# Optimization experiments

Hardware: AMD Instinct MI355X
Metric: run time of the kernel (lower is better)

The kernel has to match this reference:

```python
"""Hybrid diffusion / flow-matching backbone: one inference step serving two request groups with shared weights.

Trunk (DEPTH = 4 layers, interleaved mixers, layer i uses mixer i % 2):
  every layer = macaron half-step SwiGLU FFN -> token mixer -> macaron half-step SwiGLU FFN,
  each sub-layer wrapped in sandwich RMSNorm (pre + post) with adaLN shift/scale/gate from SiLU(cond) @ W_mod[i] + b_mod[i]
  (cond = c for latent tokens, learned c_ctx for context tokens).
  mixer 0 (layers 0, 2): FNet-style real part of the 2-D DFT over (positions, group channels) for 8 channel groups
                         after one input projection, then an output projection; context and latent are separate sequences.
  mixer 1 (layers 1, 3): 16-head attention with one combined q/k/v projection. Context queries attend densely to all
                         context keys (no position). Latent queries attend, in one softmax, to their clamped
                         min(8, ROWS) x 16 grid neighbourhood (keys gathered per query grid row, learned per-head 2-D
                         relative-position bias) plus all context keys (no bias).

Inputs:
  x_prompt (BATCH, SEQ, D_MODEL)          context tokens of new requests (group i)
  x_sample (DEC_BATCH, DEC_SEQ, D_MODEL)  noisy latent grid tokens (group ii), row = t // GRID_W, col = t % GRID_W
  cache_k, cache_v (DEC_BATCH, N_NA_LAYERS, N_HEADS, PAST_LEN, HEAD_DIM)  cached context keys / values of the
                                          attention layers (layers 1, 3) for group (ii)
  c (DEC_BATCH, D_MODEL) conditioning vectors; c_ctx (D_MODEL,) learned context modulation vector; then weights.

Output tuple (y_prompt, y_sample, new_cache_k, new_cache_v):
  y_prompt    (BATCH, SEQ, D_MODEL)
  y_sample    (DEC_BATCH, DEC_SEQ, D_MODEL)
  new_cache_k (BATCH, N_NA_LAYERS, N_HEADS, SEQ, HEAD_DIM)
  new_cache_v (BATCH, N_NA_LAYERS, N_HEADS, SEQ, HEAD_DIM)
"""
import jax, jax.numpy as jnp
from jax import lax

D_MODEL = 1024
BATCH = 16
SEQ = 256
DEPTH = 4
DEC_BATCH = 2
DEC_SEQ = 4096
PAST_LEN = 256

GRID_W = 64
N_MIXERS = 2
N_FOURIER_LAYERS = (DEPTH + 1) // 2
N_NA_LAYERS = DEPTH // 2
N_HEADS = 16
HEAD_DIM = D_MODEL // N_HEADS
N_FOURIER_GROUPS = 8
FOURIER_GROUP_DIM = D_MODEL // N_FOURIER_GROUPS
WIN_ROWS_MAX = 8
WIN_COLS = 16
D_FF = 2816
N_MOD = 9
RMS_EPS = 1e-6


def _rmsnorm(x, g):
    x32 = x.astype(jnp.float32)
    y = x32 * lax.rsqrt(jnp.mean(x32 * x32, axis=-1, keepdims=True) + RMS_EPS)
    return (y * g.astype(jnp.float32)).astype(x.dtype)


def _modulation(cond, w_mod, b_mod):
    m = jax.nn.silu(cond) @ w_mod + b_mod
    return m.reshape(cond.shape[0], N_MOD, D_MODEL)


def _modulated_prenorm(x, g, m, k):
    return _rmsnorm(x, g) * (1 + m[:, 3 * k + 1, None]) + m[:, 3 * k, None]


def _swiglu(h, w1, w2):
    gate, up = jnp.split(h @ w1, 2, axis=-1)
    return (jax.nn.silu(gate) * up) @ w2


def _half_ffn(x, m, k, g_pre, g_post, w1, w2):
    h = _modulated_prenorm(x, g_pre, m, k)
    return x + 0.5 * m[:, 3 * k + 2, None] * _rmsnorm(_swiglu(h, w1, w2), g_post)


def _fourier_mix(h, w_in, w_out):
    b, s, _ = h.shape
    u = (h @ w_in).reshape(b, s, N_FOURIER_GROUPS, FOURIER_GROUP_DIM)
    f = jnp.fft.fft2(u.astype(jnp.float32), axes=(1, 3), norm="ortho").real
    return f.astype(h.dtype).reshape(b, s, D_MODEL) @ w_out


def _split_heads(t):
    b, s, _ = t.shape
    return t.reshape(b, s, N_HEADS, HEAD_DIM).transpose(0, 2, 1, 3)


def _merge_heads(t):
    b, h, s, dh = t.shape
    return t.transpose(0, 2, 1, 3).reshape(b, s, h * dh)


def _qkv(h, w_qkv):
    q, k, v = jnp.split(h @ w_qkv, 3, axis=-1)
    return _split_heads(q) * (HEAD_DIM ** -0.5), _split_heads(k), _split_heads(v)


def _context_attention(q, k, v):
    s = jnp.einsum('bhqd,bhkd->bhqk', q, k).astype(jnp.float32)
    p = jax.nn.softmax(s, axis=-1).astype(v.dtype)
    return jnp.einsum('bhqk,bhkd->bhqd', p, v)


def _neighbourhood_attention(q, k, v, k_ctx, v_ctx, rpb, rows):
    b, h, s, dh = q.shape
    kh = min(WIN_ROWS_MAX, rows)
    qg = q.reshape(b, h, rows, GRID_W, dh)
    kg = k.reshape(b, h, rows, GRID_W, dh)
    vg = v.reshape(b, h, rows, GRID_W, dh)
    cols = jnp.arange(GRID_W)
    col_start = jnp.clip(cols - WIN_COLS // 2, 0, GRID_W - WIN_COLS)
    col_idx = col_start[:, None] + jnp.arange(WIN_COLS)[None, :]
    col_off = col_idx - cols[:, None] + (WIN_COLS - 1)
    n_loc = kh * WIN_COLS

    def row_block(r):
        rs = jnp.clip(r - kh // 2, 0, rows - kh)
        q_r = lax.dynamic_index_in_dim(qg, r, axis=2, keepdims=False)
        k_rows = lax.dynamic_slice_in_dim(kg, rs, kh, axis=2)
        v_rows = lax.dynamic_slice_in_dim(vg, rs, kh, axis=2)
        k_win = jnp.take(k_rows, col_idx, axis=3)
        v_win = jnp.take(v_rows, col_idx, axis=3)
        bias_rows = lax.dynamic_slice_in_dim(rpb, rs - r + (WIN_ROWS_MAX - 1), kh, axis=1)
        bias = jnp.take(bias_rows, col_off, axis=2).transpose(0, 2, 1, 3)
        s_loc = jnp.einsum('bhwd,bhiwjd->bhwij', q_r, k_win).astype(jnp.float32) + bias[None].astype(jnp.float32)
        s_ctx = jnp.einsum('bhwd,bhpd->bhwp', q_r, k_ctx).astype(jnp.float32)
        logits = jnp.concatenate([s_loc.reshape(b, h, GRID_W, n_loc), s_ctx], axis=-1)
        p = jax.nn.softmax(logits, axis=-1).astype(v.dtype)
        p_loc = p[..., :n_loc].reshape(b, h, GRID_W, kh, WIN_COLS)
        p_ctx = p[..., n_loc:]
        return (jnp.einsum('bhwij,bhiwjd->bhwd', p_loc, v_win)
                + jnp.einsum('bhwp,bhpd->bhwd', p_ctx, v_ctx))

    o = lax.map(row_block, jnp.arange(rows))
    return o.transpose(1, 0, 3, 2, 4).reshape(b, s, h * dh)


def setup_inputs(seed: int = 0) -> dict:
    key = jax.random.key(seed)
    ks = jax.random.split(key, 18)
    f32 = jnp.float32

    def nrm(k, shape, scale):
        return jax.random.normal(k, shape, f32) * scale

    return {
        "x_prompt": nrm(ks[0], (BATCH, SEQ, D_MODEL), 1.0),
        "x_sample": nrm(ks[1], (DEC_BATCH, DEC_SEQ, D_MODEL), 1.0),
        "cache_k": nrm(ks[2], (DEC_BATCH, N_NA_LAYERS, N_HEADS, PAST_LEN, HEAD_DIM), 1.0),
        "cache_v": nrm(ks[3], (DEC_BATCH, N_NA_LAYERS, N_HEADS, PAST_LEN, HEAD_DIM), 1.0),
        "c": nrm(ks[4], (DEC_BATCH, D_MODEL), 1.0),
        "c_ctx": nrm(ks[5], (D_MODEL,), 1.0),
        "w_mod": nrm(ks[6], (DEPTH, D_MODEL, N_MOD * D_MODEL), 0.5 * D_MODEL ** -0.5),
        "b_mod": nrm(ks[7], (DEPTH, N_MOD * D_MODEL), 0.01),
        "norm_pre": 1.0 + nrm(ks[8], (DEPTH, 3, D_MODEL), 0.02),
        "norm_post": 1.0 + nrm(ks[9], (DEPTH, 3, D_MODEL), 0.02),
        "ffn_w1": nrm(ks[10], (DEPTH, 2, D_MODEL, 2 * D_FF), D_MODEL ** -0.5),
        "ffn_w2": nrm(ks[11], (DEPTH, 2, D_FF, D_MODEL), D_FF ** -0.5),
        "four_w_in": nrm(ks[12], (N_FOURIER_LAYERS, D_MODEL, D_MODEL), D_MODEL ** -0.5),
        "four_w_out": nrm(ks[13], (N_FOURIER_LAYERS, D_MODEL, D_MODEL), D_MODEL ** -0.5),
        "na_w_qkv": nrm(ks[14], (N_NA_LAYERS, D_MODEL, 3 * D_MODEL), D_MODEL ** -0.5),
        "na_w_out": nrm(ks[15], (N_NA_LAYERS, D_MODEL, D_MODEL), D_MODEL ** -0.5),
        "na_rpb": nrm(ks[16], (N_NA_LAYERS, N_HEADS, 2 * WIN_ROWS_MAX - 1, 2 * WIN_COLS - 1), 0.02),
    }


def reference(x_prompt, x_sample, cache_k, cache_v, c, c_ctx, w_mod, b_mod, norm_pre, norm_post,
              ffn_w1, ffn_w2, four_w_in, four_w_out, na_w_qkv, na_w_out, na_rpb):
    rows = x_sample.shape[1] // GRID_W
    xp = x_prompt
    xs = x_sample
    new_k = []
    new_v = []
    for i in range(DEPTH):
        m_ctx = _modulation(c_ctx[None, :], w_mod[i], b_mod[i])
        m_lat = _modulation(c, w_mod[i], b_mod[i])
        xp = _half_ffn(xp, m_ctx, 0, norm_pre[i, 0], norm_post[i, 0], ffn_w1[i, 0], ffn_w2[i, 0])
        xs = _half_ffn(xs, m_lat, 0, norm_pre[i, 0], norm_post[i, 0], ffn_w1[i, 0], ffn_w2[i, 0])
        hp = _modulated_prenorm(xp, norm_pre[i, 1], m_ctx, 1)
        hs = _modulated_prenorm(xs, norm_pre[i, 1], m_lat, 1)
        j = i // N_MIXERS
        if i % N_MIXERS == 0:
            yp = _fourier_mix(hp, four_w_in[j], four_w_out[j])
            ys = _fourier_mix(hs, four_w_in[j], four_w_out[j])
        else:
            qp, kp, vp = _qkv(hp, na_w_qkv[j])
            new_k.append(kp)
            new_v.append(vp)
            yp = _merge_heads(_context_attention(qp, kp, vp)) @ na_w_out[j]
            qs, ks_, vs = _qkv(hs, na_w_qkv[j])
            ys = _neighbourhood_attention(qs, ks_, vs, cache_k[:, j], cache_v[:, j], na_rpb[j], rows) @ na_w_out[j]
        xp = xp + m_ctx[:, 5, None] * _rmsnorm(yp, norm_post[i, 1])
        xs = xs + m_lat[:, 5, None] * _rmsnorm(ys, norm_post[i, 1])
        xp = _half_ffn(xp, m_ctx, 2, norm_pre[i, 2], norm_post[i, 2], ffn_w1[i, 1], ffn_w2[i, 1])
        xs = _half_ffn(xs, m_lat, 2, norm_pre[i, 2], norm_post[i, 2], ffn_w1[i, 1], ffn_w2[i, 1])
    new_cache_k = jnp.stack(new_k, axis=1)
    new_cache_v = jnp.stack(new_v, axis=1)
    return (xp, xs, new_cache_k, new_cache_v)
```

## Files before the change

### kernel.hip

```cpp
#include <hip/hip_runtime.h>
#include <hip/hip_cooperative_groups.h>
#include <cstdio>
#include <cstdint>
namespace cg = cooperative_groups;
namespace pg8 {
#define PG8_LAS __attribute__((address_space(3)))
typedef unsigned short bf16_t;
typedef short bf16x8 __attribute__((ext_vector_type(8)));
typedef float f32x4 __attribute__((ext_vector_type(4)));
typedef unsigned u32x4 __attribute__((ext_vector_type(4)));
constexpr int BM = 256, BK = 64, HALF = 128, HTB = HALF * BK * 2  , STAGE_BYTES = 8 * HTB, NXCD = 8, WGM = 8;

__host__ __device__ __forceinline__ int lds_byte(int r, int c) { const int st = (r >> 4) * 2 + (c >> 5), rr = r & 15, cc = c & 31, ob = rr * 64 + cc * 2; return st * 1024 + (ob ^ (((ob >> 9) & 1) << 5)); }
__host__ __device__ __forceinline__ void stage_rc(int b, int& R, int& C) { const int st = b / 1024, sb = b % 1024, swz = sb ^ (((sb >> 9) & 1) << 5); R = (st >> 1) * 16 + swz / 64; C = (st & 1) * 32 + (swz % 64) / 2; }
__host__ __device__ __forceinline__ int perm32(int rho) { const int n = rho >> 4, i = rho & 15; return 8 * (i >> 2) + 4 * n + (i & 3); }

struct Unit { int pm, pn, z; unsigned offA, offB; };
struct Gemm { const bf16_t* A; const bf16_t* Bt; int M, N, K; };


template <class Epi, class Sched, bool ALIGN_EPI = false, bool SP2 = false>
__device__ __forceinline__ void gemm_phase(PG8_LAS unsigned char* lds, const Gemm g, const Sched& S, const Epi& E) {
    int tid = threadIdx.x; asm volatile("" : "+v"(tid));
    const int wid = __builtin_amdgcn_readfirstlane(tid >> 6), lane = tid & 63, wr = wid >> 2, wc = wid & 3, fr = lane & 15, fq = lane >> 4;
// ... 238 lines not shown
                            for (int e = 0; e < 4; e += 2) { const int c = coff + bj * 128 + wc * 32 + 8 * fq + 4 * n + e; const unsigned w = pk2(acc[ai][bj][m][n][e], acc[ai][bj][m][n][e + 1]);
                                VT[(size_t)c * T + r] = (bf16_t)(w & 0xffffu); VT[(size_t)(c + 1) * T + r] = (bf16_t)(w >> 16); } }
        }
        if (u.pm < 16) {
            float* dst = out + (size_t)T * D + (sect == 1 ? (size_t)0 : (size_t)16 * 2 * 16 * 256 * 64) + (size_t)(u.pm * 2 + jl) * 16 * 256 * 64;
#pragma unroll
            for (int ai = 0; ai < 2; ++ai)
#pragma unroll
                for (int m = 0; m < 4; ++m) { const int s = ai * 128 + wr * 64 + m * 16 + fr;
#pragma unroll
                    for (int bj = 0; bj < 2; ++bj) { const int c = coff + bj * 128 + wc * 32 + 8 * fq; float* p = dst + ((size_t)(c >> 6) * 256 + s) * 64 + (c & 63);
                        *(f32x4*)p = acc[ai][bj][m][0]; *(f32x4*)(p + 4) = acc[ai][bj][m][1]; } }
        }
    }
};

__device__ __forceinline__ void ew_phase(const bool FIRST, const bool LAST, const float* xin_p, const float* xin_s, float* x, const bf16_t* y, const float* modg, int gi, float coef, const float* gpost,
                                         const float* gpre, const float* modn, int si, bf16_t* h, int gw, int NGW, int lane) {
    for (int r = gw; r < T; r += NGW) {
        const int ci = r < TP ? 0 : 1 + ((r - TP) >> 12);
        f32x4 xv[4];
        if (FIRST) {
            const float* src = r < TP ? xin_p + (size_t)r * D : xin_s + (size_t)(r - TP) * D;
#pragma unroll
            for (int j = 0; j < 4; ++j) xv[j] = *(const f32x4*)(src + 256 * j + 4 * lane);
        } else {
            const float* xr = x + (size_t)r * D; const bf16_t* yr = y + (size_t)r * D;
            f32x4 yv[4]; float ss = 0.f;
#pragma unroll
            for (int j = 0; j < 4; ++j) { xv[j] = *(const f32x4*)(xr + 256 * j + 4 * lane); const u32x2 yb = *(const u32x2*)(yr + 256 * j + 4 * lane);
                yv[j] = (f32x4){bf2f(yb.x & 0xffffu), bf2f(yb.x >> 16), bf2f(yb.y & 0xffffu), bf2f(yb.y >> 16)};
                ss += (yv[j][0] * yv[j][0] + yv[j][1] * yv[j][1]) + (yv[j][2] * yv[j][2] + yv[j][3] * yv[j][3]); }
            const float ry = coef * __builtin_amdgcn_rsqf(wave_sum(ss) * (1.f / D) + EPS);
            const float* mg = modg + ci * 9216 + gi * 1024;
#pragma unroll
            for (int j = 0; j < 4; ++j) { const f32x4 g = *(const f32x4*)(mg + 256 * j + 4 * lane), gp = *(const f32x4*)(gpost + 256 * j + 4 * lane); xv[j] += ry * g * gp * yv[j]; }
        }
        float* xo = x + (size_t)r * D;
#pragma unroll
        for (int j = 0; j < 4; ++j) *(f32x4*)(xo + 256 * j + 4 * lane) = xv[j];
        if (!LAST) {
            float ss = 0.f;
#pragma unroll
            for (int j = 0; j < 4; ++j) ss += (xv[j][0] * xv[j][0] + xv[j][1] * xv[j][1]) + (xv[j][2] * xv[j][2] + xv[j][3] * xv[j][3]);
            const float rx = __builtin_amdgcn_rsqf(wave_sum(ss) * (1.f / D) + EPS);
            const float* msh = modn + ci * 9216 + si * 1024; const float* msc = msh + 1024; bf16_t* hr = h + (size_t)r * D;
#pragma unroll
            for (int j = 0; j < 4; ++j) { const f32x4 gp = *(const f32x4*)(gpre + 256 * j + 4 * lane), sh = *(const f32x4*)(msh + 256 * j + 4 * lane), sc = *(const f32x4*)(msc + 256 * j + 4 * lane);
                const f32x4 hv = xv[j] * rx * gp * (1.f + sc) + sh; u32x2 w; w.x = pk2(hv[0], hv[1]); w.y = pk2(hv[2], hv[3]); *(u32x2*)(hr + 256 * j + 4 * lane) = w; }
        }
    }
}

__device__ __forceinline__ void transpose_item(const float* W, int N, bf16_t* WT, size_t ldw, int dst_row0, int dst_col0, LAS float* scr, int k0, int n0, int lane) {
#pragma unroll 8
    for (int i = 0; i < 32; ++i) { const int kk = 2 * i + (lane >> 5); scr[kk * 33 + (lane & 31)] = W[(size_t)(k0 + kk) * N + n0 + (lane & 31)]; }
    asm volatile("s_waitcnt lgkmcnt(0)" ::: "memory");
    const int c = lane & 7;
#pragma unroll
    for (int j = 0; j < 4; ++j) { const int n = (lane >> 3) + 8 * j; const LAS float* s = scr + (8 * c) * 33 + n;
        u32x4 o; o.x = pk2(s[0 * 33], s[1 * 33]); o.y = pk2(s[2 * 33], s[3 * 33]); o.z = pk2(s[4 * 33], s[5 * 33]); o.w = pk2(s[6 * 33], s[7 * 33]);
        *(u32x4*)(WT + (size_t)(dst_row0 + n) * ldw + dst_col0 + k0 + 8 * c) = o; }
    asm volatile("s_waitcnt lgkmcnt(0)" ::: "memory");
}

struct Args { const float* in[17]; float* out; unsigned char* ws; };

__device__ __forceinline__ void prologue(const Args& a, LAS unsigned char* lds, int G, int tid, unsigned char* ws) {
    const int lane = tid & 63, wave = __builtin_amdgcn_readfirstlane(tid >> 6);
    {
        LAS float* ssc = (LAS float*)lds; LAS float* red = (LAS float*)(lds + 16384);
        const float* c = a.in[4]; const float* cctx = a.in[5];
        for (int i = tid; i < 3 * 1024; i += NTHR) { const int ci = i >> 10, k = i & 1023; const float v = ci == 0 ? cctx[k] : c[(ci - 1) * 1024 + k];
            ssc[i] = v * __builtin_amdgcn_rcpf(1.f + __builtin_amdgcn_exp2f(-v * LOG2E)); }
        __syncthreads();
        const int cg4 = tid & 31, ks = tid >> 5;
        for (int item = blockIdx.x; item < 4 * 72; item += G) {
            const int l = item / 72, jc = item % 72;
            const float* wp = a.in[6] + (size_t)l * 1024 * 9216 + (size_t)(ks * 64) * 9216 + jc * 128 + cg4 * 4;
            f32x4 a0 = {0.f, 0.f, 0.f, 0.f}, a1 = a0, a2 = a0;
#pragma unroll 8
            for (int kk = 0; kk < 64; ++kk) { const f32x4 w = *(const f32x4*)(wp + (size_t)kk * 9216); const int k = ks * 64 + kk;
                a0 += ssc[k] * w; a1 += ssc[1024 + k] * w; a2 += ssc[2048 + k] * w; }
            __syncthreads();
#pragma unroll
            for (int e = 0; e < 4; ++e) { red[(ks * 3 + 0) * 128 + cg4 * 4 + e] = a0[e]; red[(ks * 3 + 1) * 128 + cg4 * 4 + e] = a1[e]; red[(ks * 3 + 2) * 128 + cg4 * 4 + e] = a2[e]; }
            __syncthreads();
            if (tid < 384) { const int ci = tid >> 7, col = tid & 127; float s = a.in[7][l * 9216 + jc * 128 + col];
#pragma unroll
                for (int q = 0; q < 16; ++q) s += red[(q * 3 + ci) * 128 + col];
                ((float*)(ws + WS_MOD))[(l * 3 + ci) * 9216 + jc * 128 + col] = s; }
        }
        __syncthreads();
    }
    {
        LAS float* scr = (LAS float*)(lds + wave * 16384);
        const int gw = blockIdx.x * NWAVES + wave, NGW = G * NWAVES;
        constexpr int I_W1 = 8 * 2816, I_W2 = 8 * 1408, I_FO = 2 * 1024, I_QKV = 2 * 1536, I_WO = 2 * 512, I_CV = 64 * 8;
        constexpr int NITEMS = I_W1 + I_W2 + I_FO + I_QKV + I_WO + I_CV;
        for (int it = gw; it < NITEMS; it += NGW) {
            int r = it;
            if (r < I_W1) { const int mat = r / 2816, rem = r % 2816, kb = rem / 176, nb = rem % 176, n0 = nb * 32;
                const int row0 = n0 < FF ? 256 * (n0 / 128) + (n0 % 128) : 256 * ((n0 - FF) / 128) + 128 + ((n0 - FF) % 128);
                transpose_item(a.in[10] + (size_t)mat * 1024 * 5632, 5632, (bf16_t*)(ws + WS_W1T) + (size_t)mat * 5632 * 1024, 1024, row0, 0, scr, kb * 64, n0, lane); continue; } r -= I_W1;
            if (r < I_W2) { const int mat = r / 1408, rem = r % 1408, kb = rem / 32, nb = rem % 32;
                transpose_item(a.in[11] + (size_t)mat * FF * 1024, 1024, (bf16_t*)(ws + WS_W2T) + (size_t)mat * 1024 * FF, FF, nb * 32, 0, scr, kb * 64, nb * 32, lane); continue; } r -= I_W2;
            if (r < I_FO) { const int mat = r / 1024, rem = r % 1024, dup = rem / 512, rem2 = rem % 512, kb = rem2 / 32, nb = rem2 % 32;
                transpose_item(a.in[13] + (size_t)mat * 1024 * 1024, 1024, (bf16_t*)(ws + WS_FOUTT) + (size_t)mat * 1024 * 2048, 2048, nb * 32, dup * 1024, scr, kb * 64, nb * 32, lane); continue; } r -= I_FO;
            if (r < I_QKV) { const int mat = r / 1536, rem = r % 1536, kb = rem / 96, nb = rem % 96;
                transpose_item(a.in[14] + (size_t)mat * 1024 * 3072, 3072, (bf16_t*)(ws + WS_WQKVT) + (size_t)mat * 3072 * 1024, 1024, nb * 32, 0, scr, kb * 64, nb * 32, lane); continue; } r -= I_QKV;
            if (r < I_WO) { const int mat = r / 512, rem = r % 512, kb = rem / 32, nb = rem % 32;
                transpose_item(a.in[15] + (size_t)mat * 1024 * 1024, 1024, (bf16_t*)(ws + WS_WOT) + (size_t)mat * 1024 * 1024, 1024, nb * 32, 0, scr, kb * 64, nb * 32, lane); continue; } r -= I_WO;
            { const int mat = r / 8, rem = r % 8, kb = rem / 2, nb = rem % 2;
                transpose_item(a.in[3] + (size_t)mat * 256 * 64, 64, (bf16_t*)(ws + WS_CVT) + (size_t)mat * 64 * 256, 256, nb * 32, 0, scr, kb * 64, nb * 32, lane); }
        }
    }
    {
        const long gt = (long)blockIdx.x * NTHR + tid, NT = (long)G * NTHR;
        for (long i = gt; i < 12288 + 12288 + 14880; i += NT) {
            float* dst = (float*)(ws + WS_SMALL); dst[i] = i < 12288 ? a.in[8][i] : (i < 24576 ? a.in[9][i - 12288] : a.in[16][i - 24576]); }
        constexpr long E_WIN = 2L * 1024 * 1024 / 8, E_CK = 1024L * 1024 / 8, E_CST = 2048L * 1024 / 8, E_DS = 2L * 4096 * 4096 / 8, E_DP = 2L * 256 * 256 / 8;
        constexpr long NE = E_WIN + E_CK + E_CST + E_DS + E_DP;
        for (long it = gt; it < NE; it += NT) {
            long r = it; u32x4 o;
            if (r < E_WIN + E_CK) { const float* src; bf16_t* dst;
                if (r < E_WIN) { src = a.in[12] + r * 8; dst = (bf16_t*)(ws + WS_WINB) + r * 8; } else { r -= E_WIN; src = a.in[2] + r * 8; dst = (bf16_t*)(ws + WS_CK) + r * 8; }
                const f32x4 v0 = *(const f32x4*)src, v1 = *(const f32x4*)(src + 4);
                o.x = pk2(v0[0], v0[1]); o.y = pk2(v0[2], v0[3]); o.z = pk2(v1[0], v1[1]); o.w = pk2(v1[2], v1[3]); *(u32x4*)dst = o; continue; }
            r -= E_WIN + E_CK;
            if (r < E_CST) { const int mp = (int)(r >> 7), c0 = (int)(r & 127) * 8, cs = mp >> 10, n = mp & 1023, g = n >> 7, q = n & 127;
                float v[8];
#pragma unroll
                for (int e = 0; e < 8; ++e) { const int cc = (c0 & 127) + e; const float fr = (float)((cc * q) & 127) * (1.f / 128.f);
                    const float t = cs ? __builtin_amdgcn_sinf(fr) : __builtin_amdgcn_cosf(fr); v[e] = ((c0 >> 7) == g) ? t * 0.08838834764831845f : 0.f; }
                o.x = pk2(v[0], v[1]); o.y = pk2(v[2], v[3]); o.z = pk2(v[4], v[5]); o.w = pk2(v[6], v[7]); *(u32x4*)((bf16_t*)(ws + WS_CST) + r * 8) = o; continue; }
            r -= E_CST;
            if (r < E_DS) { const int mat = (int)(r >> 21), rem = (int)(r & ((1 << 21) - 1)), p = rem >> 9, s0 = (rem & 511) * 8;
                float v[8];
#pragma unroll
                for (int e = 0; e < 8; ++e) { const float fr = (float)((p * (s0 + e)) & 4095) * (1.f / 4096.f);
                    v[e] = mat ? -__builtin_amdgcn_sinf(fr) * (1.f / 64.f) : __builtin_amdgcn_cosf(fr) * (1.f / 64.f); }
                o.x = pk2(v[0], v[1]); o.y = pk2(v[2], v[3]); o.z = pk2(v[4], v[5]); o.w = pk2(v[6], v[7]); *(u32x4*)((bf16_t*)(ws + WS_DFTS) + r * 8) = o; continue; }
            r -= E_DS;
            { const int mat = (int)(r >> 13), rem = (int)(r & 8191), p = rem >> 5, s0 = (rem & 31) * 8;
                float v[8];
#pragma unroll
                for (int e = 0; e < 8; ++e) { const float fr = (float)((p * (s0 + e)) & 255) * (1.f / 256.f);
                    v[e] = mat ? -__builtin_amdgcn_sinf(fr) * (1.f / 16.f) : __builtin_amdgcn_cosf(fr) * (1.f / 16.f); }
                o.x = pk2(v[0], v[1]); o.y = pk2(v[2], v[3]); o.z = pk2(v[4], v[5]); o.w = pk2(v[6], v[7]); *(u32x4*)((bf16_t*)(ws + WS_DFTP) + r * 8) = o; }
        }
    }
}

template <bool LOCAL>
__device__ __forceinline__ void attn_chunk(f32x4 (&o)[4], float& m, float& l, const bf16x8 (&qf)[2], const bf16_t* kl, size_t kstride, const bf16_t* vl, size_t vstride,
                                           const float* rpbh, int i0, int rs, int r, int cs0, int c, int fr, int fq) {
    constexpr int RJ = LOCAL ? 64 : 32;
    f32x4 s[4];
#pragma unroll
    for (int t = 0; t < 4; ++t) { const size_t toff = (size_t)((t >> 1) * RJ + (t & 1) * 16); s[t] = (f32x4){0.f, 0.f, 0.f, 0.f};
#pragma unroll
        for (int kk = 0; kk < 2; ++kk) { const bf16x8 kf = *(const bf16x8*)(kl + toff * kstride + kk * 32); s[t] = __builtin_amdgcn_mfma_f32_16x16x32_bf16(kf, qf[kk], s[t], 0, 0, 0); } }
    if (LOCAL) {
        const int cstart = c < 8 ? 0 : (c > 56 ? 48 : c - 8);
#pragma unroll
        for (int t = 0; t < 4; ++t) { const int i = i0 + (t >> 1); const float* bp = rpbh + (rs + i - r + 7) * 31 + 15 - c;
#pragma unroll
            for (int j = 0; j < 4; ++j) { const int kc = cs0 + 16 * (t & 1) + 4 * fq + j; const bool ok = kc >= cstart && kc < cstart + 16;
                const float bias = ok ? bp[kc] : 0.f; s[t][j] = ok ? s[t][j] + bias * LOG2E : -1e30f; } }
    }
    float mx = s[0][0];
#pragma unroll
    for (int t = 0; t < 4; ++t)
#pragma unroll
        for (int j = 0; j < 4; ++j) mx = fmaxf(mx, s[t][j]);
    mx = fmaxf(mx, __shfl_xor(mx, 16)); mx = fmaxf(mx, __shfl_xor(mx, 32));
    const float mn = fmaxf(m, mx), alpha = __builtin_amdgcn_exp2f(m - mn); m = mn;
    float ls = 0.f;
#pragma unroll
    for (int t = 0; t < 4; ++t)
#pragma unroll
        for (int j = 0; j < 4; ++j) { s[t][j] = __builtin_amdgcn_exp2f(s[t][j] - mn); ls += s[t][j]; }
    l = l * alpha + ls;
#pragma unroll
    for (int j = 0; j < 4; ++j) { const float af = __shfl(alpha, 4 * fq + j);
#pragma unroll
        for (int dt = 0; dt < 4; ++dt) o[dt][j] *= af; }
#pragma unroll
    for (int kb2 = 0; kb2 < 2; ++kb2) {
        u32x4 pw; pw.x = pk2(s[2 * kb2][0], s[2 * kb2][1]); pw.y = pk2(s[2 * kb2][2], s[2 * kb2][3]); pw.z = pk2(s[2 * kb2 + 1][0], s[2 * kb2 + 1][1]); pw.w = pk2(s[2 * kb2 + 1][2], s[2 * kb2 + 1][3]);
        const bf16x8 pa = __builtin_bit_cast(bf16x8, pw);
#pragma unroll
        for (int dt = 0; dt < 4; ++dt) { const bf16_t* vp = vl + (size_t)(dt * 16) * vstride + kb2 * RJ;
            u32x4 vw; const u32x2 v0 = *(const u32x2*)vp, v1 = *(const u32x2*)(vp + 16); vw.x = v0.x; vw.y = v0.y; vw.z = v1.x; vw.w = v1.y;
            o[dt] = __builtin_amdgcn_mfma_f32_16x16x32_bf16(pa, __builtin_bit_cast(bf16x8, vw), o[dt], 0, 0, 0); }
    }
}

__device__ __forceinline__ void attn_phase(const bf16_t* Q, const bf16_t* Kb, const bf16_t* VT, const bf16_t* ck, const bf16_t* cvt, const float* rpb, bf16_t* O, int jl, int gw, int NGW, int lane) {
    const int fr = lane & 15, fq = lane >> 4;
    for (int u = gw; u < 12288; u += NGW) {
        const int k3 = u / 3, m3 = u % 3;
        f32x4 o[4]; float m = -1e30f, l = 0.f; bf16x8 qf[2];
#pragma unroll
        for (int dt = 0; dt < 4; ++dt) o[dt] = (f32x4){0.f, 0.f, 0.f, 0.f};
        int tokq0, hh;
        if (m3 < 2) {
            const int su = k3 * 2 + m3, quarter = su & 3, r = (su >> 2) & 63; hh = (su >> 8) & 15; const int b = su >> 12;
            const int c0 = quarter * 16, cs0 = c0 < 8 ? 0 : (c0 - 8 > 32 ? 32 : c0 - 8), rs = r < 4 ? 0 : (r > 60 ? 56 : r - 4);
            tokq0 = TP + b * 4096 + r * 64 + c0;
            const bf16_t* qp = Q + (size_t)(tokq0 + fr) * D + hh * 64 + fq * 8; qf[0] = *(const bf16x8*)qp; qf[1] = *(const bf16x8*)(qp + 32);
            const bf16_t* kc = ck + (size_t)((b * 2 + jl) * 16 + hh) * 256 * 64 + (size_t)fr * 64 + fq * 8;
            const bf16_t* vc = cvt + (size_t)((b * 2 + jl) * 16 + hh) * 64 * 256 + (size_t)fr * 256 + fq * 4;
            for (int ch = 0; ch < 4; ++ch) attn_chunk<false>(o, m, l, qf, kc + (size_t)ch * 64 * 64, 64, vc + ch * 64, 256, nullptr, 0, 0, 0, 0, 0, fr, fq);
            const float* rpbh = rpb + hh * 15 * 31;
            for (int ch = 0; ch < 4; ++ch) { const int tok = TP + b * 4096 + (rs + 2 * ch) * 64 + cs0;
                attn_chunk<true>(o, m, l, qf, Kb + (size_t)(tok + fr) * D + hh * 64 + fq * 8, D, VT + (size_t)(hh * 64 + fr) * T + tok + fq * 4, T, rpbh, 2 * ch, rs, r, cs0, c0 + fr, fr, fq); }
        } else {
            const int pu = k3, qt = pu & 15; hh = (pu >> 4) & 15; const int b = pu >> 8;
            tokq0 = b * 256 + qt * 16;
            const bf16_t* qp = Q + (size_t)(tokq0 + fr) * D + hh * 64 + fq * 8; qf[0] = *(const bf16x8*)qp; qf[1] = *(const bf16x8*)(qp + 32);
            for (int ch = 0; ch < 4; ++ch) { const int tok = b * 256 + ch * 64;
                attn_chunk<false>(o, m, l, qf, Kb + (size_t)(tok + fr) * D + hh * 64 + fq * 8, D, VT + (size_t)(hh * 64 + fr) * T + tok + fq * 4, T, nullptr, 0, 0, 0, 0, 0, fr, fq); }
        }
        float lt = l + __shfl_xor(l, 16); lt += __shfl_xor(lt, 32);
        const float inv = __builtin_amdgcn_rcpf(lt);
#pragma unroll
        for (int j = 0; j < 4; ++j) { const float ij = __shfl(inv, 4 * fq + j); bf16_t* op = O + (size_t)(tokq0 + 4 * fq + j) * D + hh * 64 + fr;
#pragma unroll
            for (int dt = 0; dt < 4; ++dt) op[dt * 16] = (bf16_t)(pk2(o[dt][j] * ij, 0.f) & 0xffffu); }
    }
}

#define XB_TMO      128
#define XB_XCNT(j)  (256  + 64 * (j))
#define XB_XSUB(j)  (1280 + 64 * (j))
#define XB_XGEN(j)  (2304 + 64 * (j))
#define XB_TOP      3328
#define XB_TOPGEN   3392
#define XCD_BAR_WORDS 3456
#define XB_SPIN_CAP (1u << 18)

__device__ __forceinline__ unsigned xb_ld(unsigned* p)              { return __hip_atomic_load(p, __ATOMIC_RELAXED, __HIP_MEMORY_SCOPE_AGENT); }
__device__ __forceinline__ unsigned xb_add(unsigned* p, unsigned v) { return __hip_atomic_fetch_add(p, v, __ATOMIC_RELAXED, __HIP_MEMORY_SCOPE_AGENT); }
__device__ __forceinline__ unsigned xb_xcc_id() { return (unsigned)__builtin_amdgcn_s_getreg((3 << 11) | 20) & 0xFu; }
#define XB_SPIN(cond, bar) do { unsigned _sp = 0; while (cond) { __builtin_amdgcn_s_sleep(1); \
    if ((++_sp & 255u) == 0u) { if (xb_ld(&(bar)[XB_TMO])) break; if (_sp > XB_SPIN_CAP) { atomicAdd(&(bar)[XB_TMO], 1u); break; } } } } while (0)

struct XcdBarrier {
    unsigned* bar; unsigned x;
    volatile LAS unsigned* st;
};

__device__ __forceinline__ XcdBarrier xcd_barrier_post(unsigned* bar, volatile LAS unsigned* st) {
    XcdBarrier b; b.bar = bar; b.x = xb_xcc_id(); b.st = st;
    if (threadIdx.x == 0) (void)xb_add(&bar[XB_XCNT(b.x)], 1u);
    return b;
}
__device__ __forceinline__ void xcd_barrier_complete(unsigned* bar, unsigned x, unsigned& nloc, unsigned& nx) {
    const unsigned G = gridDim.x * gridDim.y * gridDim.z;
    unsigned sum, cnt, mine, sp = 0u;
    for (;;) {
        sum = 0u; cnt = 0u; mine = 0u;
#pragma unroll
        for (unsigned j = 0; j < 16; ++j) { const unsigned c = xb_ld(&bar[XB_XCNT(j)]); sum += c; cnt += (c > 0u) ? 1u : 0u; mine = (j == x) ? c : mine; }
        if (sum == G) break;
        __builtin_amdgcn_s_sleep(1);
        if ((++sp & 255u) == 0u) { if (xb_ld(&bar[XB_TMO])) break; if (sp > XB_SPIN_CAP) { atomicAdd(&bar[XB_TMO], 1u); break; } }
    }
    nloc = mine > 0u ? mine : 1u; nx = cnt > 0u ? cnt : 1u;
}

__device__ __forceinline__ void xcd_barrier(const XcdBarrier& b) {
    asm volatile("s_waitcnt vmcnt(0)" ::: "memory");
    __syncthreads();
    if (threadIdx.x == 0) {
        unsigned* bar = b.bar;
        __builtin_amdgcn_s_waitcnt(0);
        unsigned nloc = b.st[0], nx = b.st[1];
        if (nloc == 0u) { xcd_barrier_complete(bar, b.x, nloc, nx); b.st[0] = nloc; b.st[1] = nx; }
        const unsigned old = xb_add(&bar[XB_XSUB(b.x)], 1u);
        const unsigned gen = old / nloc;
        if (old + 1u == (gen + 1u) * nloc) {
            __builtin_amdgcn_fence(__ATOMIC_RELEASE, "agent");
            asm volatile("s_waitcnt vmcnt(0)" ::: "memory");
            const unsigned og = xb_add(&bar[XB_TOP], 1u);
            const unsigned tg = og / nx;
            if (og + 1u == (tg + 1u) * nx) xb_add(&bar[XB_TOPGEN], 1u);
            else XB_SPIN(xb_ld(&bar[XB_TOPGEN]) == tg, bar);
            __builtin_amdgcn_fence(__ATOMIC_ACQUIRE, "agent");
            xb_add(&bar[XB_XGEN(b.x)], 1u);
            asm volatile("s_waitcnt vmcnt(0)" ::: "memory");
        } else {
            XB_SPIN(xb_ld(&bar[XB_XGEN(b.x)]) == gen, bar);
            __builtin_amdgcn_fence(__ATOMIC_ACQUIRE, "agent");
            asm volatile("s_waitcnt vmcnt(0)" ::: "memory");
        }
    }
    __syncthreads();
}

__global__ void __launch_bounds__(NTHR, 2) fwd_megakernel(Args a) {
    extern __shared__ __attribute__((aligned(16))) unsigned char lds_raw[];
    cg::grid_group grid = cg::this_grid();
    LAS unsigned char* lds = (LAS unsigned char*)lds_raw;
    const int G = gridDim.x, cu = blockIdx.x, NGW = G * NWAVES;
    volatile LAS unsigned* MISC = (volatile LAS unsigned*)(lds + 131072);
    if (threadIdx.x < 64) MISC[threadIdx.x] = 0u;
    __syncthreads();
    (void)xcd_barrier_post((unsigned*)(a.ws + WS_CTL), MISC + 8);
#define GRID_BAR() do { XcdBarrier bar_; bar_.bar = (unsigned*)(ws + WS_CTL); bar_.x = xb_xcc_id(); bar_.st = (volatile LAS unsigned*)(lds + 131072) + 8; xcd_barrier(bar_); } while (0)
    {
        int tid = threadIdx.x; asm volatile("" : "+v"(tid));
        unsigned char* ws = a.ws; asm volatile("" : "+s"(ws));
        const int lane = tid & 63, wave = __builtin_amdgcn_readfirstlane(tid >> 6), gw = cu * NWAVES + wave;
        prologue(a, lds, G, tid, ws);
        asm volatile("s_waitcnt vmcnt(0)" ::: "memory"); __syncthreads();
        grid.sync();
        __builtin_amdgcn_fence(__ATOMIC_ACQUIRE, "agent"); asm volatile("s_waitcnt vmcnt(0)" ::: "memory"); __syncthreads();
        ew_phase(true, false, a.in[0], a.in[1], a.out, nullptr, nullptr, 0, 0.f, nullptr, (const float*)(ws + WS_SMALL), (const float*)(ws + WS_MOD), 0, (bf16_t*)(ws + WS_H), gw, NGW, lane);
    }
    constexpr int NPH = 2 + 11 * NL;
    for (int ph = 1; ph < NPH; ++ph) {
        const int q = ph - 2, l = ph < 2 ? 0 : q / 11, k = ph < 2 ? -1 : q % 11, jl = l >> 1; const bool four = (l & 1) == 0;
        bool sync_after = ph != NPH - 1;
        int tid = threadIdx.x; asm volatile("" : "+v"(tid));
        unsigned char* ws = a.ws; asm volatile("" : "+s"(ws));
        const int lane = tid & 63, wave = __builtin_amdgcn_readfirstlane(tid >> 6), gw = cu * NWAVES + wave;
        const float* npre = (const float*)(ws + WS_SMALL); const float* npost = npre + 12288;
        if (k == 2 || k == 7 || k == 10) {
            const float* modl = (const float*)(ws + WS_MOD) + (size_t)l * 3 * 9216;
            const int kk = k == 2 ? 0 : (k == 7 ? 1 : 2); const bool last = (k == 10 && l == NL - 1);
            const float* gpre = k == 10 ? npre + ((l + 1) * 3) * D : npre + (l * 3 + kk + 1) * D;
            ew_phase(false, last, nullptr, nullptr, a.out, (const bf16_t*)(ws + WS_Y), modl, 3 * kk + 2, kk == 1 ? 1.0f : 0.5f, npost + (l * 3 + kk) * D, gpre, k == 10 ? modl + 3 * 9216 : modl, k == 10 ? 0 : 3 * kk + 3,
                     (bf16_t*)(ws + WS_H), gw, NGW, lane);
        } else if (k == 4 && !four) {
            attn_phase((const bf16_t*)(ws + WS_MIX), (const bf16_t*)(ws + WS_MIX + 24 * MiB), (const bf16_t*)(ws + WS_MIX + 48 * MiB), (const bf16_t*)(ws + WS_CK), (const bf16_t*)(ws + WS_CVT),
                       npre + 24576 + (size_t)jl * 16 * 15 * 31, (bf16_t*)(ws + WS_MIX + 72 * MiB), jl, gw, NGW, lane);
        } else if (k == 5 && !four) {
            sync_after = false;
        } else {
            const bf16_t *A, *Bt; int M = T, N = 1024, K = 1024, nZ = 1, kind = EK_Y; unsigned zAl = 0, zBh = 0, zBl = 0;
            if (k == -1) { A = (const bf16_t*)(ws + WS_CST); Bt = (const bf16_t*)(ws + WS_WINB); M = 2048; nZ = 2; zBl = 1024u * 1024u * 2u; kind = EK_FOLD; }
            else if (k == 0 || k == 8) { A = (const bf16_t*)(ws + WS_H); Bt = (const bf16_t*)(ws + WS_W1T) + (size_t)(l * 2 + (k == 8)) * 5632 * 1024; N = 5632; kind = EK_SWIGLU; }
            else if (k == 1 || k == 9) { A = (const bf16_t*)(ws + WS_A); Bt = (const bf16_t*)(ws + WS_W2T) + (size_t)(l * 2 + (k == 9)) * 1024 * FF; K = FF; }
            else if (k == 3) {
                if (four) { A = (const bf16_t*)(ws + WS_FINT) + (size_t)jl * 2048 * 1024; Bt = (const bf16_t*)(ws + WS_H); M = 2048; N = T; kind = EK_UT; }
                else { A = (const bf16_t*)(ws + WS_H); Bt = (const bf16_t*)(ws + WS_WQKVT) + (size_t)jl * 3072 * 1024; N = 3072; kind = EK_QKV; }
            } else if (k == 4) { A = (const bf16_t*)(ws + WS_DFTP); Bt = (const bf16_t*)(ws + WS_MIX); M = 256; K = 256; nZ = 32; zAl = 256u * 256u * 2u; zBh = 2048u * 256u * 2u; zBl = 1024u * 256u * 2u; kind = EK_POSP; sync_after = false; }
            else if (k == 5) { A = (const bf16_t*)(ws + WS_DFTS); Bt = (const bf16_t*)(ws + WS_MIX) + (size_t)16 * 2048 * 256; M = 4096; K = 4096; nZ = 4; zAl = 4096u * 4096u * 2u; zBh = 2048u * 4096u * 2u; zBl = 1024u * 4096u * 2u; kind = EK_POSS; }
            else {
                if (four) { A = (const bf16_t*)(ws + WS_MIX + 48 * MiB); Bt = (const bf16_t*)(ws + WS_FOUTT) + (size_t)jl * 1024 * 2048; K = 2048; }
                else { A = (const bf16_t*)(ws + WS_MIX + 72 * MiB); Bt = (const bf16_t*)(ws + WS_WOT) + (size_t)jl * 1024 * 1024; }
            }
            pg8::Gemm g{A, Bt, M, N, K}; Order S; S.init(M, N, K, nZ, G, cu, zAl, zBh, zBl);
            EpiMulti E{kind, jl, ws, a.out}; pg8::gemm_phase<EpiMulti, Order, true, true>(lds, g, S, E);
        }
        if (sync_after) GRID_BAR();
    }
}

extern "C" void kernel_launch(void* const* d_in, const int* in_sizes, int n_in, void* d_out, int out_size, void* d_ws, size_t ws_size, hipStream_t stream) {
    static int grid = 0;
    if (grid == 0) {
        if (n_in != 17 || ws_size < WS_END) { fprintf(stderr, "kernel_launch: unexpected n_in %d or ws_size %zu\n", n_in, ws_size); grid = -1; return; }
        int dev = 0, cus = 0, per_cu = 0;
        hipGetDevice(&dev); hipDeviceGetAttribute(&cus, hipDeviceAttributeMultiprocessorCount, dev);
        hipFuncSetAttribute((const void*)fwd_megakernel, hipFuncAttributeMaxDynamicSharedMemorySize, LDS_BYTES);
        hipOccupancyMaxActiveBlocksPerMultiprocessor(&per_cu, (const void*)fwd_megakernel, NTHR, LDS_BYTES);
        if (per_cu < 1) { fprintf(stderr, "kernel_launch: occupancy query says %d blocks per CU\n", per_cu); per_cu = 1; }
        (void)hipGetLastError();
        grid = cus;
    }
    if (grid < 0) return;
    if (hipMemsetAsync((char*)d_ws + WS_CTL, 0, CTL_BYTES, stream) != hipSuccess) { fprintf(stderr, "kernel_launch: memset failed\n"); return; }
    Args a{};
    for (int i = 0; i < 17; ++i) a.in[i] = (const float*)d_in[i];
    a.out = (float*)d_out; a.ws = (unsigned char*)d_ws;
    void* args[] = {&a};
    hipError_t e = hipLaunchCooperativeKernel((const void*)fwd_megakernel, dim3(grid), dim3(NTHR), args, LDS_BYTES, stream);
    if (e != hipSuccess) fprintf(stderr, "cooperative launch failed: %s (grid %d)\n", hipGetErrorString(e), grid);
}
```

Before: 3.553 ms.

## Stage attention V tiles and relative-position bias in LDS with per-CU work groups

Restructures the attention phase so that each workgroup owns one (batch, head, row-block) group. It stages the cached-context V, the local-window V rows and the pre-scaled RPB table into LDS, which are then shared across its waves. K fragments for the next chunk are prefetched into registers while the current chunk is computed, giving software pipelining. The aim is to cut redundant global V and bias loads, which were previously made per wave with strided access, at the cost of extra __syncthreads barriers and coarser load balancing across CUs.

```diff
diff --git a/kernel.hip b/kernel.hip
--- a/kernel.hip
+++ b/kernel.hip
@@ -414,22 +414,31 @@
     }
 }
 
-template <bool LOCAL>
-__device__ __forceinline__ void attn_chunk(f32x4 (&o)[4], float& m, float& l, const bf16x8 (&qf)[2], const bf16_t* kl, size_t kstride, const bf16_t* vl, size_t vstride,
-                                           const float* rpbh, int i0, int rs, int r, int cs0, int c, int fr, int fq) {
-    constexpr int RJ = LOCAL ? 64 : 32;
+constexpr int VS_CTX = 256 + 16, VS_LOC = 576 + 16;
+constexpr int ALDS_VCTX = 0, ALDS_VLOC = 64 * VS_CTX * 2, ALDS_RPB = ALDS_VLOC + 64 * VS_LOC * 2;
+static_assert(ALDS_RPB + 465 * 4 <= 131072, "attention LDS map");
+struct KSrc { const char* base; unsigned voff, s16, sRJ, chunk; };
+__device__ __forceinline__ void attn_loadk(bf16x8 (&kf)[8], const char* ubase, unsigned voff, unsigned s16, unsigned sRJ) {
+#pragma unroll
+    for (int t = 0; t < 4; ++t) { const char* tb = ubase + (size_t)((t & 1) * s16 + (t >> 1) * sRJ);
+#pragma unroll
+        for (int kk = 0; kk < 2; ++kk) kf[t * 2 + kk] = *(const bf16x8*)(tb + voff + kk * 64); }
+}
+__device__ __forceinline__ void attn_chunk(const bool LOCAL, f32x4 (&o)[4], float& m, float& l, const bf16x8 (&qf)[2], const bf16x8 (&kf)[8], const LAS bf16_t* vl, int vstride,
+                                           const LAS float* rp, int i0, int rs, int r, int cs0, int c, int fr, int fq) {
+    const int RJ = LOCAL ? 64 : 32;
     f32x4 s[4];
 #pragma unroll
-    for (int t = 0; t < 4; ++t) { const size_t toff = (size_t)((t >> 1) * RJ + (t & 1) * 16); s[t] = (f32x4){0.f, 0.f, 0.f, 0.f};
-#pragma unroll
-        for (int kk = 0; kk < 2; ++kk) { const bf16x8 kf = *(const bf16x8*)(kl + toff * kstride + kk * 32); s[t] = __builtin_amdgcn_mfma_f32_16x16x32_bf16(kf, qf[kk], s[t], 0, 0, 0); } }
+    for (int t = 0; t < 4; ++t) { s[t] = (f32x4){0.f, 0.f, 0.f, 0.f};
+#pragma unroll
+        for (int kk = 0; kk < 2; ++kk) s[t] = __builtin_amdgcn_mfma_f32_16x16x32_bf16(kf[t * 2 + kk], qf[kk], s[t], 0, 0, 0); }
     if (LOCAL) {
         const int cstart = c < 8 ? 0 : (c > 56 ? 48 : c - 8);
 #pragma unroll
-        for (int t = 0; t < 4; ++t) { const int i = i0 + (t >> 1); const float* bp = rpbh + (rs + i - r + 7) * 31 + 15 - c;
+        for (int t = 0; t < 4; ++t) { const int i = i0 + (t >> 1); const int bo = (rs + i - r + 7) * 31 + 15 - c;
 #pragma unroll
             for (int j = 0; j < 4; ++j) { const int kc = cs0 + 16 * (t & 1) + 4 * fq + j; const bool ok = kc >= cstart && kc < cstart + 16;
-                const float bias = ok ? bp[kc] : 0.f; s[t][j] = ok ? s[t][j] + bias * LOG2E : -1e30f; } }
+                const float bias = rp[ok ? bo + kc : 0]; s[t][j] = ok ? s[t][j] + bias : -1e30f; } }
     }
     float mx = s[0][0];
 #pragma unroll
@@ -453,45 +462,73 @@
         u32x4 pw; pw.x = pk2(s[2 * kb2][0], s[2 * kb2][1]); pw.y = pk2(s[2 * kb2][2], s[2 * kb2][3]); pw.z = pk2(s[2 * kb2 + 1][0], s[2 * kb2 + 1][1]); pw.w = pk2(s[2 * kb2 + 1][2], s[2 * kb2 + 1][3]);
         const bf16x8 pa = __builtin_bit_cast(bf16x8, pw);
 #pragma unroll
-        for (int dt = 0; dt < 4; ++dt) { const bf16_t* vp = vl + (size_t)(dt * 16) * vstride + kb2 * RJ;
-            u32x4 vw; const u32x2 v0 = *(const u32x2*)vp, v1 = *(const u32x2*)(vp + 16); vw.x = v0.x; vw.y = v0.y; vw.z = v1.x; vw.w = v1.y;
+        for (int dt = 0; dt < 4; ++dt) { const LAS bf16_t* vp = vl + dt * 16 * vstride + kb2 * RJ;
+            u32x4 vw; const u32x2 v0 = *(const LAS u32x2*)vp, v1 = *(const LAS u32x2*)(vp + 16); vw.x = v0.x; vw.y = v0.y; vw.z = v1.x; vw.w = v1.y;
             o[dt] = __builtin_amdgcn_mfma_f32_16x16x32_bf16(pa, __builtin_bit_cast(bf16x8, vw), o[dt], 0, 0, 0); }
     }
 }
-
-__device__ __forceinline__ void attn_phase(const bf16_t* Q, const bf16_t* Kb, const bf16_t* VT, const bf16_t* ck, const bf16_t* cvt, const float* rpb, bf16_t* O, int jl, int gw, int NGW, int lane) {
-    const int fr = lane & 15, fq = lane >> 4;
-    for (int u = gw; u < 12288; u += NGW) {
-        const int k3 = u / 3, m3 = u % 3;
-        f32x4 o[4]; float m = -1e30f, l = 0.f; bf16x8 qf[2];
-#pragma unroll
-        for (int dt = 0; dt < 4; ++dt) o[dt] = (f32x4){0.f, 0.f, 0.f, 0.f};
-        int tokq0, hh;
-        if (m3 < 2) {
-            const int su = k3 * 2 + m3, quarter = su & 3, r = (su >> 2) & 63; hh = (su >> 8) & 15; const int b = su >> 12;
-            const int c0 = quarter * 16, cs0 = c0 < 8 ? 0 : (c0 - 8 > 32 ? 32 : c0 - 8), rs = r < 4 ? 0 : (r > 60 ? 56 : r - 4);
-            tokq0 = TP + b * 4096 + r * 64 + c0;
-            const bf16_t* qp = Q + (size_t)(tokq0 + fr) * D + hh * 64 + fq * 8; qf[0] = *(const bf16x8*)qp; qf[1] = *(const bf16x8*)(qp + 32);
-            const bf16_t* kc = ck + (size_t)((b * 2 + jl) * 16 + hh) * 256 * 64 + (size_t)fr * 64 + fq * 8;
-            const bf16_t* vc = cvt + (size_t)((b * 2 + jl) * 16 + hh) * 64 * 256 + (size_t)fr * 256 + fq * 4;
-            for (int ch = 0; ch < 4; ++ch) attn_chunk<false>(o, m, l, qf, kc + (size_t)ch * 64 * 64, 64, vc + ch * 64, 256, nullptr, 0, 0, 0, 0, 0, fr, fq);
-            const float* rpbh = rpb + hh * 15 * 31;
-            for (int ch = 0; ch < 4; ++ch) { const int tok = TP + b * 4096 + (rs + 2 * ch) * 64 + cs0;
-                attn_chunk<true>(o, m, l, qf, Kb + (size_t)(tok + fr) * D + hh * 64 + fq * 8, D, VT + (size_t)(hh * 64 + fr) * T + tok + fq * 4, T, rpbh, 2 * ch, rs, r, cs0, c0 + fr, fr, fq); }
-        } else {
-            const int pu = k3, qt = pu & 15; hh = (pu >> 4) & 15; const int b = pu >> 8;
-            tokq0 = b * 256 + qt * 16;
-            const bf16_t* qp = Q + (size_t)(tokq0 + fr) * D + hh * 64 + fq * 8; qf[0] = *(const bf16x8*)qp; qf[1] = *(const bf16x8*)(qp + 32);
-            for (int ch = 0; ch < 4; ++ch) { const int tok = b * 256 + ch * 64;
-                attn_chunk<false>(o, m, l, qf, Kb + (size_t)(tok + fr) * D + hh * 64 + fq * 8, D, VT + (size_t)(hh * 64 + fr) * T + tok + fq * 4, T, nullptr, 0, 0, 0, 0, 0, fr, fq); }
-        }
-        float lt = l + __shfl_xor(l, 16); lt += __shfl_xor(lt, 32);
-        const float inv = __builtin_amdgcn_rcpf(lt);
-#pragma unroll
-        for (int j = 0; j < 4; ++j) { const float ij = __shfl(inv, 4 * fq + j); bf16_t* op = O + (size_t)(tokq0 + 4 * fq + j) * D + hh * 64 + fr;
-#pragma unroll
-            for (int dt = 0; dt < 4; ++dt) op[dt * 16] = (bf16_t)(pk2(o[dt][j] * ij, 0.f) & 0xffffu); }
-    }
+__device__ __forceinline__ void attn_wave(const bf16_t* Q, bf16_t* O, int tokq0, int hh, int nch, const KSrc ka, const KSrc kb, const LAS bf16_t* va, const LAS bf16_t* vb,
+                                          const LAS float* rp, int rs, int r, int cs0, int c, int fr, int fq) {
+    f32x4 o[4]; float m = -1e30f, l = 0.f; bf16x8 qf[2];
+#pragma unroll
+    for (int dt = 0; dt < 4; ++dt) o[dt] = (f32x4){0.f, 0.f, 0.f, 0.f};
+    const bf16_t* qp = Q + (size_t)(tokq0 + fr) * D + hh * 64 + fq * 8; qf[0] = *(const bf16x8*)qp; qf[1] = *(const bf16x8*)(qp + 32);
+    bf16x8 kcur[8], knext[8];
+    attn_loadk(kcur, ka.base, ka.voff, ka.s16, ka.sRJ);
+#pragma unroll 1
+    for (int ch = 0; ch < nch; ++ch) {
+        const int c1 = ch + 1 < nch ? ch + 1 : ch; const bool l1 = c1 >= 4;
+        attn_loadk(knext, l1 ? kb.base + (size_t)(c1 - 4) * kb.chunk : ka.base + (size_t)c1 * ka.chunk, l1 ? kb.voff : ka.voff, l1 ? kb.s16 : ka.s16, l1 ? kb.sRJ : ka.sRJ);
+        const bool loc = ch >= 4;
+        attn_chunk(loc, o, m, l, qf, kcur, loc ? vb + (ch - 4) * 128 : va + ch * 64, loc ? VS_LOC : VS_CTX, rp, 2 * (ch - 4), rs, r, cs0, c, fr, fq);
+#pragma unroll
+        for (int i = 0; i < 8; ++i) kcur[i] = knext[i];
+    }
+    float lt = l + __shfl_xor(l, 16); lt += __shfl_xor(lt, 32);
+    const float inv = __builtin_amdgcn_rcpf(lt);
+#pragma unroll
+    for (int j = 0; j < 4; ++j) { const float ij = __shfl(inv, 4 * fq + j); bf16_t* op = O + (size_t)(tokq0 + 4 * fq + j) * D + hh * 64 + fr;
+#pragma unroll
+        for (int dt = 0; dt < 4; ++dt) op[dt * 16] = (bf16_t)(pk2(o[dt][j] * ij, 0.f) & 0xffffu); }
+}
+
+__device__ __forceinline__ void attn_phase(LAS unsigned char* lds, const bf16_t* Q, const bf16_t* Kb, const bf16_t* VT, const bf16_t* ck, const bf16_t* cvt, const float* rpb, bf16_t* O, int jl, int cu, int G, int tid) {
+    const int lane = tid & 63, wave = __builtin_amdgcn_readfirstlane(tid >> 6), fr = lane & 15, fq = lane >> 4;
+    LAS bf16_t* vctx = (LAS bf16_t*)(lds + ALDS_VCTX); LAS bf16_t* vloc = (LAS bf16_t*)(lds + ALDS_VLOC); LAS float* rp = (LAS float*)(lds + ALDS_RPB);
+    for (int grp = cu; grp < 256; grp += G) {
+        const int b = grp >> 7, hh = (grp >> 3) & 15, rq = grp & 7;
+        __syncthreads();
+        { const bf16_t* src = cvt + (size_t)((b * 2 + jl) * 16 + hh) * 64 * 256;
+#pragma unroll
+          for (int i = 0; i < 4; ++i) { const int p = tid + i * NTHR, d = p >> 5, ch = p & 31; *(LAS u32x4*)(vctx + d * VS_CTX + ch * 8) = *(const u32x4*)(src + d * 256 + ch * 8); }
+          if (tid < 465) rp[tid] = rpb[hh * 465 + tid] * LOG2E; }
+        KSrc ka; ka.base = (const char*)(ck + (size_t)((b * 2 + jl) * 16 + hh) * 256 * 64); ka.voff = (unsigned)(fr * 64 + fq * 8) * 2u; ka.s16 = 16u * 64u * 2u; ka.sRJ = 32u * 64u * 2u; ka.chunk = 64u * 64u * 2u;
+#pragma unroll 1
+        for (int rpi = 0; rpi < 4; ++rpi) {
+            const int r0 = rq * 8 + rpi * 2, rsA = r0 < 4 ? 0 : (r0 > 60 ? 56 : r0 - 4);
+            if (rpi > 0) __syncthreads();
+            { const int d = tid >> 3, ch = tid & 7; const bf16_t* src = VT + (size_t)(hh * 64 + d) * T + TP + b * 4096 + rsA * 64 + ch * 8;
+#pragma unroll
+              for (int i = 0; i < 9; ++i) if (rsA + i < 64) *(LAS u32x4*)(vloc + d * VS_LOC + i * 64 + ch * 8) = *(const u32x4*)(src + i * 64); }
+            __syncthreads();
+            const int r = r0 + (wave >> 2), quarter = wave & 3, c0 = quarter * 16, cs0 = c0 < 8 ? 0 : (c0 - 8 > 32 ? 32 : c0 - 8), rs = r < 4 ? 0 : (r > 60 ? 56 : r - 4);
+            KSrc kb; kb.base = (const char*)(Kb + (size_t)(TP + b * 4096 + rs * 64 + cs0) * D + hh * 64); kb.voff = (unsigned)(fr * D + fq * 8) * 2u; kb.s16 = 16u * D * 2u; kb.sRJ = 64u * D * 2u; kb.chunk = 128u * D * 2u;
+            attn_wave(Q, O, TP + b * 4096 + r * 64 + c0, hh, 8, ka, kb, vctx + fr * VS_CTX + fq * 4, vloc + fr * VS_LOC + (rs - rsA) * 64 + cs0 + fq * 4, rp, rs, r, cs0, c0 + fr, fr, fq);
+        }
+    }
+    for (int pu = cu; pu < 256; pu += G) {
+        const int b = pu >> 4, hh = pu & 15;
+        __syncthreads();
+        { const bf16_t* src = VT + (size_t)(hh * 64) * T + b * 256;
+#pragma unroll
+          for (int i = 0; i < 4; ++i) { const int p = tid + i * NTHR, d = p >> 5, ch = p & 31; *(LAS u32x4*)(vctx + d * VS_CTX + ch * 8) = *(const u32x4*)(src + (size_t)d * T + ch * 8); } }
+        __syncthreads();
+        KSrc ka; ka.base = (const char*)(Kb + (size_t)(b * 256) * D + hh * 64); ka.voff = (unsigned)(fr * D + fq * 8) * 2u; ka.s16 = 16u * D * 2u; ka.sRJ = 32u * D * 2u; ka.chunk = 64u * D * 2u;
+#pragma unroll 1
+        for (int qi = 0; qi < 2; ++qi)
+            attn_wave(Q, O, b * 256 + (wave * 2 + qi) * 16, hh, 4, ka, ka, vctx + fr * VS_CTX + fq * 4, vctx, rp, 0, 0, 0, 0, fr, fq);
+    }
+    __syncthreads();
 }
 
 #define XB_TMO      128
@@ -574,7 +611,7 @@
 #define GRID_BAR() do { XcdBarrier bar_; bar_.bar = (unsigned*)(ws + WS_CTL); bar_.x = xb_xcc_id(); bar_.st = (volatile LAS unsigned*)(lds + 131072) + 8; xcd_barrier(bar_); } while (0)
     {
         int tid = threadIdx.x; asm volatile("" : "+v"(tid));
-        unsigned char* ws = a.ws; asm volatile("" : "+s"(ws));
+        size_t wsoff = 0; asm volatile("" : "+s"(wsoff)); unsigned char* ws = a.ws + wsoff;
         const int lane = tid & 63, wave = __builtin_amdgcn_readfirstlane(tid >> 6), gw = cu * NWAVES + wave;
         prologue(a, lds, G, tid, ws);
         asm volatile("s_waitcnt vmcnt(0)" ::: "memory"); __syncthreads();
@@ -587,7 +624,7 @@
         const int q = ph - 2, l = ph < 2 ? 0 : q / 11, k = ph < 2 ? -1 : q % 11, jl = l >> 1; const bool four = (l & 1) == 0;
         bool sync_after = ph != NPH - 1;
         int tid = threadIdx.x; asm volatile("" : "+v"(tid));
-        unsigned char* ws = a.ws; asm volatile("" : "+s"(ws));
+        size_t wsoff = 0; asm volatile("" : "+s"(wsoff)); unsigned char* ws = a.ws + wsoff;
         const int lane = tid & 63, wave = __builtin_amdgcn_readfirstlane(tid >> 6), gw = cu * NWAVES + wave;
         const float* npre = (const float*)(ws + WS_SMALL); const float* npost = npre + 12288;
         if (k == 2 || k == 7 || k == 10) {
@@ -597,8 +634,8 @@
             ew_phase(false, last, nullptr, nullptr, a.out, (const bf16_t*)(ws + WS_Y), modl, 3 * kk + 2, kk == 1 ? 1.0f : 0.5f, npost + (l * 3 + kk) * D, gpre, k == 10 ? modl + 3 * 9216 : modl, k == 10 ? 0 : 3 * kk + 3,
                      (bf16_t*)(ws + WS_H), gw, NGW, lane);
         } else if (k == 4 && !four) {
-            attn_phase((const bf16_t*)(ws + WS_MIX), (const bf16_t*)(ws + WS_MIX + 24 * MiB), (const bf16_t*)(ws + WS_MIX + 48 * MiB), (const bf16_t*)(ws + WS_CK), (const bf16_t*)(ws + WS_CVT),
-                       npre + 24576 + (size_t)jl * 16 * 15 * 31, (bf16_t*)(ws + WS_MIX + 72 * MiB), jl, gw, NGW, lane);
+            attn_phase(lds, (const bf16_t*)(ws + WS_MIX), (const bf16_t*)(ws + WS_MIX + 24 * MiB), (const bf16_t*)(ws + WS_MIX + 48 * MiB), (const bf16_t*)(ws + WS_CK), (const bf16_t*)(ws + WS_CVT),
+                       npre + 24576 + (size_t)jl * 16 * 15 * 31, (bf16_t*)(ws + WS_MIX + 72 * MiB), jl, cu, G, tid);
         } else if (k == 5 && !four) {
             sync_after = false;
         } else {
```

New measurement: 3.280 ms. 1.08x faster.
